# Performance work log

Hardware: AMD Instinct MI355X
Metric: run time of the kernel (lower is better)

## Reference

```python
import math
import jax
import jax.numpy as jnp
from jax import lax
import numpy as np

D_MODEL = 1024
BATCH = 16
SEQ = 4096
DEPTH = 4

HEAD_DIM = 64
GRID_W = 64
EPS = 1e-6
NEG_INF = -1e30

NA_HEADS = 4
NA_KH_MAX = 8
NA_KW = 16

DIL_HEADS = 8
DIL_PATTERNS = ((128, 1), (512, 4), (2048, 16))
DIL_BLK = 128

MLA_HEADS = 4
MLA_Q_LORA = 384
MLA_KV_LORA = 256
MLA_NOPE = 64
MLA_ROPE = 32
MLA_V = 64
MLA_BLK = 128
ROPE_THETA = 10000.0

T5_BUCKETS = 32
T5_MAX_DIST = 1024

D_FF = 2816
CONV_W = 3

D_A = NA_HEADS * HEAD_DIM
D_B = DIL_HEADS * HEAD_DIM
D_C = MLA_HEADS * MLA_V
D_MIX = D_A + D_B + D_C
D_IN = 3 * D_A + 3 * D_B + MLA_Q_LORA + MLA_KV_LORA + MLA_ROPE
N_MOD = 6


def rms_norm(x, g):
    xf = x.astype(jnp.float32)
    y = xf * lax.rsqrt(jnp.mean(xf * xf, axis=-1, keepdims=True) + EPS)
    return (y * g.astype(jnp.float32)).astype(x.dtype)


def rope_tables(seq_len):
    inv_freq = jnp.asarray(ROPE_THETA ** (-np.arange(0, MLA_ROPE, 2, dtype=np.float32) / MLA_ROPE), jnp.float32)
    ang = jnp.arange(seq_len, dtype=jnp.float32)[:, None] * inv_freq[None, :]
    return jnp.cos(ang), jnp.sin(ang)


def apply_rope(x, cos, sin):
    half = x.shape[-1] // 2
    x1, x2 = x[..., :half], x[..., half:]
    c = cos[None, :, None, :].astype(x.dtype)
    s = sin[None, :, None, :].astype(x.dtype)
    return jnp.concatenate([x1 * c - x2 * s, x1 * s + x2 * c], axis=-1)


def neighbourhood_attention(q, k, v, rpb):
    B, S, H, Dh = q.shape
    rows = S // GRID_W
    kh = min(NA_KH_MAX, rows)
    qg = q.reshape(B, rows, GRID_W, H, Dh)
    kg = k.reshape(B, rows, GRID_W, H, Dh)
    vg = v.reshape(B, rows, GRID_W, H, Dh)
    col = np.arange(GRID_W)
    c_start = np.clip(col - NA_KW // 2, 0, GRID_W - NA_KW)
    c_idx = c_start[:, None] + np.arange(NA_KW)[None, :]
    d_col = c_idx - col[:, None] + (NA_KW - 1)
    row = np.arange(rows)
    r_start = np.clip(row - kh // 2, 0, rows - kh)
    d_row = r_start[:, None] + np.arange(kh)[None, :] - row[:, None] + (NA_KH_MAX - 1)
    scale = Dh ** -0.5

    def one_row(args):
        r, r0, dr = args
        q_r = lax.dynamic_index_in_dim(qg, r, axis=1, keepdims=False)
        k_r = lax.dynamic_slice_in_dim(kg, r0, kh, axis=1)[:, :, c_idx]
        v_r = lax.dynamic_slice_in_dim(vg, r0, kh, axis=1)[:, :, c_idx]
        bias = rpb[:, dr[:, None, None], d_col[None, :, :]]
        s = jnp.einsum("bwhd,biwjhd->bhwij", q_r, k_r).astype(jnp.float32) * scale
        s = s + jnp.transpose(bias, (0, 2, 1, 3)).astype(jnp.float32)[None]
        p = jax.nn.softmax(s.reshape(B, H, GRID_W, kh * NA_KW), axis=-1)
        p = p.reshape(B, H, GRID_W, kh, NA_KW).astype(v.dtype)
        return jnp.einsum("bhwij,biwjhd->bwhd", p, v_r)

    out = lax.map(one_row, (jnp.arange(rows, dtype=jnp.int32),
                            jnp.asarray(r_start, jnp.int32),
                            jnp.asarray(d_row, jnp.int32)))
    return jnp.transpose(out, (1, 0, 2, 3, 4)).reshape(B, S, H, Dh)


def t5_bucket(rel):
    nb = T5_BUCKETS // 2
    max_exact = nb // 2
    n = np.abs(rel)
    large = max_exact + (np.log(np.maximum(n, 1) / max_exact)
                         / math.log(T5_MAX_DIST / max_exact) * (nb - max_exact)).astype(np.int64)
    large = np.minimum(large, nb - 1)
    return (np.where(rel > 0, nb, 0) + np.where(n < max_exact, n, large)).astype(np.int32)


def dilated_branch(q, k, v, t5_table, window, dilation):
    B, S, H, Dh = q.shape
    d = dilation
    half = window // (2 * d)
    L = S // d
    nblk = -(-L // DIL_BLK)
    Lp = nblk * DIL_BLK
    kb_len = DIL_BLK + 2 * half

    def residue_major(t):
        return jnp.transpose(t.reshape(B, L, d, H, Dh), (0, 2, 1, 3, 4))

    qr = jnp.pad(residue_major(q), ((0, 0), (0, 0), (0, Lp - L), (0, 0), (0, 0)))
    qr = qr.reshape(B, d, nblk, DIL_BLK, H, Dh)
    kv_pad = ((0, 0), (0, 0), (half, Lp - L + half), (0, 0), (0, 0))
    k_idx = np.arange(nblk)[:, None] * DIL_BLK + np.arange(kb_len)[None, :]
    kr = jnp.take(jnp.pad(residue_major(k), kv_pad), k_idx, axis=2)
    vr = jnp.take(jnp.pad(residue_major(v), kv_pad), k_idx, axis=2)

    a = np.arange(DIL_BLK)[:, None]
    j = np.arange(kb_len)[None, :]
    rel_m = j - half - a
    m_key = np.arange(nblk)[:, None, None] * DIL_BLK + (j - half)[None]
    valid = (np.abs(rel_m) <= half)[None] & (m_key >= 0) & (m_key < L)
    bias = jnp.transpose(t5_table[t5_bucket(rel_m * d)], (2, 0, 1)).astype(jnp.float32)

    s = jnp.einsum("brnqhd,brnkhd->brnhqk", qr, kr).astype(jnp.float32) * (Dh ** -0.5)
    s = jnp.where(valid[None, None, :, None], s + bias, NEG_INF)
    lse = jax.nn.logsumexp(s, axis=-1)
    p = jnp.exp(s - lse[..., None]).astype(v.dtype)
    o = jnp.einsum("brnhqk,brnkhd->brnqhd", p, vr)
    o = o.reshape(B, d, Lp, H, Dh)[:, :, :L]
    o = jnp.transpose(o, (0, 2, 1, 3, 4)).reshape(B, S, H, Dh)
    lse = jnp.transpose(lse, (0, 1, 2, 4, 3)).reshape(B, d, Lp, H)[:, :, :L]
    lse = jnp.transpose(lse, (0, 2, 1, 3)).reshape(B, S, H)
    return o, lse


def dilated_attention(q, k, v, t5_table):
    outs, lses = [], []
    for window, dilation in DIL_PATTERNS:
        o, lse = dilated_branch(q, k, v, t5_table, window, dilation)
        outs.append(o)
        lses.append(lse)
    w = jax.nn.softmax(jnp.stack(lses, axis=0), axis=0)
    mixed = jnp.sum(w[..., None] * jnp.stack(outs, axis=0).astype(jnp.float32), axis=0)
    return mixed.astype(q.dtype)


def latent_attention(c_q, c_kv, k_rope_raw, g_q, g_kv, w_uq, w_ukv, cos, sin):
    B, S, _ = c_q.shape
    q = (rms_norm(c_q, g_q) @ w_uq).reshape(B, S, MLA_HEADS, MLA_NOPE + MLA_ROPE)
    q_nope, q_rope = q[..., :MLA_NOPE], apply_rope(q[..., MLA_NOPE:], cos, sin)
    kv = (rms_norm(c_kv, g_kv) @ w_ukv).reshape(B, S, MLA_HEADS, MLA_NOPE + MLA_V)
    k_nope, v = kv[..., :MLA_NOPE], kv[..., MLA_NOPE:]
    k_rope = apply_rope(k_rope_raw[:, :, None, :], cos, sin)[:, :, 0]
    nb = S // MLA_BLK
    scale = (MLA_NOPE + MLA_ROPE) ** -0.5

    def to_blocks(t):
        return jnp.moveaxis(t.reshape(B, nb, MLA_BLK, MLA_HEADS, t.shape[-1]), 1, 0)

    def one_block(args):
        qn, qr = args
        s = jnp.einsum("bqhd,bkhd->bhqk", qn, k_nope) + jnp.einsum("bqhd,bkd->bhqk", qr, k_rope)
        p = jax.nn.softmax(s.astype(jnp.float32) * scale, axis=-1).astype(v.dtype)
        return jnp.einsum("bhqk,bkhd->bqhd", p, v)

    o = lax.map(one_block, (to_blocks(q_nope), to_blocks(q_rope)))
    return jnp.moveaxis(o, 0, 1).reshape(B, S, MLA_HEADS * MLA_V)


def hybrid_mixer(h, w_in, rpb, t5_table, g_q, g_kv, w_uq, w_ukv, w_out, cos, sin):
    B, S, _ = h.shape
    z = h @ w_in
    bounds = [int(b) for b in np.cumsum([D_A, D_A, D_A, D_B, D_B, D_B, MLA_Q_LORA, MLA_KV_LORA])]
    q_a, k_a, v_a, q_b, k_b, v_b, c_q, c_kv, k_rope_raw = jnp.split(z, bounds, axis=-1)

    def heads(t, n):
        return t.reshape(B, S, n, HEAD_DIM)

    o_a = neighbourhood_attention(heads(q_a, NA_HEADS), heads(k_a, NA_HEADS),
                                  heads(v_a, NA_HEADS), rpb).reshape(B, S, D_A)
    o_b = dilated_attention(heads(q_b, DIL_HEADS), heads(k_b, DIL_HEADS),
                            heads(v_b, DIL_HEADS), t5_table).reshape(B, S, D_B)
    o_c = latent_attention(c_q, c_kv, k_rope_raw, g_q, g_kv, w_uq, w_ukv, cos, sin)
    return jnp.concatenate([o_a, o_b, o_c], axis=-1) @ w_out


def conv_ffn(h, w_up, conv_w, conv_b, w_down):
    S = h.shape[1]
    a, g = jnp.split(h @ w_up, 2, axis=-1)
    pad = CONV_W // 2
    gp = jnp.pad(g, ((0, 0), (pad, pad), (0, 0)))
    gc = conv_b
    for i in range(CONV_W):
        gc = gc + gp[:, i:i + S] * conv_w[i]
    return (jax.nn.gelu(gc) * a) @ w_down


def setup_inputs(seed: int = 0) -> dict:
    key = jax.random.key(seed)
    ks = jax.random.split(key, 20)

    def nrm(k, shape, s):
        return jax.random.normal(k, shape, jnp.float32) * s

    def gain(k, shape):
        return 1.0 + 0.05 * jax.random.normal(k, shape, jnp.float32)

    return {
        "x": nrm(ks[0], (BATCH, SEQ, D_MODEL), 1.0),
        "c": nrm(ks[1], (BATCH, D_MODEL), 1.0),
        "w_ada": nrm(ks[2], (DEPTH, D_MODEL, N_MOD * D_MODEL), 0.5 * D_MODEL ** -0.5),
        "b_ada": nrm(ks[3], (DEPTH, N_MOD * D_MODEL), 0.02),
        "g_pre_mix": gain(ks[4], (DEPTH, D_MODEL)),
        "g_post_mix": gain(ks[5], (DEPTH, D_MODEL)),
        "g_pre_ffn": gain(ks[6], (DEPTH, D_MODEL)),
        "g_post_ffn": gain(ks[7], (DEPTH, D_MODEL)),
        "w_in": nrm(ks[8], (DEPTH, D_MODEL, D_IN), D_MODEL ** -0.5),
        "na_rpb": nrm(ks[9], (DEPTH, NA_HEADS, 2 * NA_KH_MAX - 1, 2 * NA_KW - 1), 0.1),
        "t5_table": nrm(ks[10], (T5_BUCKETS, DIL_HEADS), 0.1),
        "mla_g_q": gain(ks[11], (DEPTH, MLA_Q_LORA)),
        "mla_g_kv": gain(ks[12], (DEPTH, MLA_KV_LORA)),
        "w_uq": nrm(ks[13], (DEPTH, MLA_Q_LORA, MLA_HEADS * (MLA_NOPE + MLA_ROPE)), MLA_Q_LORA ** -0.5),
        "w_ukv": nrm(ks[14], (DEPTH, MLA_KV_LORA, MLA_HEADS * (MLA_NOPE + MLA_V)), MLA_KV_LORA ** -0.5),
        "w_out": nrm(ks[15], (DEPTH, D_MIX, D_MODEL), D_MIX ** -0.5),
        "w_up": nrm(ks[16], (DEPTH, D_MODEL, 2 * D_FF), D_MODEL ** -0.5),
        "conv_w": nrm(ks[17], (DEPTH, CONV_W, D_FF), CONV_W ** -0.5),
        "conv_b": nrm(ks[18], (DEPTH, D_FF), 0.02),
        "w_down": nrm(ks[19], (DEPTH, D_FF, D_MODEL), D_FF ** -0.5),
    }


def reference(x, c, w_ada, b_ada, g_pre_mix, g_post_mix, g_pre_ffn, g_post_ffn, w_in, na_rpb,
              t5_table, mla_g_q, mla_g_kv, w_uq, w_ukv, w_out, w_up, conv_w, conv_b, w_down):
    S = x.shape[1]
    cos, sin = rope_tables(S)
    c_act = jax.nn.silu(c)
    for l in range(DEPTH):
        mod = c_act @ w_ada[l] + b_ada[l]
        sh1, sc1, g1, sh2, sc2, g2 = [m[:, None, :] for m in jnp.split(mod, N_MOD, axis=-1)]
        h = rms_norm(x, g_pre_mix[l]) * (1.0 + sc1) + sh1
        y = hybrid_mixer(h, w_in[l], na_rpb[l], t5_table, mla_g_q[l], mla_g_kv[l],
                         w_uq[l], w_ukv[l], w_out[l], cos, sin)
        x = x + g1 * rms_norm(y, g_post_mix[l])
        h = rms_norm(x, g_pre_ffn[l]) * (1.0 + sc2) + sh2
        y = conv_ffn(h, w_up[l], conv_w[l], conv_b[l], w_down[l])
        x = x + g2 * rms_norm(y, g_post_ffn[l])
    return x
```

## Files before the change

kernel.hip:

```cpp
#include <hip/hip_runtime.h>
#include <hip/hip_cooperative_groups.h>
#include <cstdint>
#include <cstdio>
namespace cg = cooperative_groups;

#define LAS __attribute__((address_space(3)))
typedef unsigned short bf16_t;
typedef short bf16x8 __attribute__((ext_vector_type(8)));
typedef short s16x4 __attribute__((ext_vector_type(4)));
typedef float f32x4 __attribute__((ext_vector_type(4)));
typedef float f32x2 __attribute__((ext_vector_type(2)));
typedef unsigned u32x4 __attribute__((ext_vector_type(4)));
typedef unsigned u32x2 __attribute__((ext_vector_type(2)));
typedef __bf16 bf16x2_t __attribute__((ext_vector_type(2)));

constexpr int DM = 1024, NB = 16, SEQ = 4096, MTOK = NB * SEQ, DEPTH = 4;
constexpr int DIN = 2976, ZLD = 3072, DFF = 2816;
constexpr int ZC_QA = 0, ZC_KA = 256, ZC_VA = 512, ZC_QB = 768, ZC_KB = 1280, ZC_VB = 1792, ZC_CQ = 2304, ZC_CKV = 2688, ZC_KR = 2944;
constexpr float EPS = 1e-6f, LOG2E = 1.4426950408889634f;
constexpr int NTHR = 512, NWAVE = 8;
constexpr int S64 = 160, S96 = 224;

constexpr size_t MiB = 1u << 20;
constexpr size_t WS_MOD = 0;
constexpr size_t WS_BAR = MiB + 768 * 1024;
constexpr size_t WS_ROPE = 2 * MiB;
constexpr size_t WS_RQ = 3 * MiB;
constexpr size_t WS_LUT = 3 * MiB + 512 * 1024;
constexpr size_t WS_LSE = 4 * MiB;
constexpr size_t WS_W = 16 * MiB;
constexpr size_t WL_STRIDE = 26 * MiB;
constexpr size_t WL_IN = 0, WL_OUT = 6 * MiB, WL_UP = 8 * MiB, WL_DOWN = 19 * MiB, WL_UQ = 24 * MiB + 512 * 1024, WL_UKV = 25 * MiB;
constexpr size_t WS_XN = 120 * MiB;
constexpr size_t WS_Z = 248 * MiB;
constexpr size_t WS_Q = 632 * MiB;
constexpr size_t WS_KV = 680 * MiB;
constexpr size_t WS_PART = 744 * MiB;
constexpr size_t WS_G = 248 * MiB;
constexpr size_t WS_HID = 600 * MiB;
constexpr size_t WS_END = 952 * MiB;

__device__ __forceinline__ unsigned pk2(float lo, float hi) { f32x2 v = {lo, hi}; bf16x2_t b = __builtin_convertvector(v, bf16x2_t); return __builtin_bit_cast(unsigned, b); }
__device__ __forceinline__ float bflo(unsigned u) { return __uint_as_float(u << 16); }
__device__ __forceinline__ float bfhi(unsigned u) { return __uint_as_float(u & 0xffff0000u); }
__device__ __forceinline__ float wave_sum(float v) {
#pragma unroll
    for (int o = 1; o < 64; o <<= 1) v += __shfl_xor(v, o);
    return v;
}
__device__ __forceinline__ u32x4 scale_bf8(u32x4 v, float s) {
    u32x4 r;
    r.x = pk2(bflo(v.x) * s, bfhi(v.x) * s); r.y = pk2(bflo(v.y) * s, bfhi(v.y) * s);
    r.z = pk2(bflo(v.z) * s, bfhi(v.z) * s); r.w = pk2(bflo(v.w) * s, bfhi(v.w) * s);
    return r;
}

namespace pg8 {
constexpr int BM = 256, BK = 64, HALF = 128, HTB = HALF * BK * 2, STAGE_BYTES = 8 * HTB, NXCD = 8, WGM = 8;
__device__ __forceinline__ int lds_byte(int r, int c) { const int st = (r >> 4) * 2 + (c >> 5), rr = r & 15, cc = c & 31, ob = rr * 64 + cc * 2; return st * 1024 + (ob ^ (((ob >> 9) & 1) << 5)); }
__device__ __forceinline__ void stage_rc(int b, int& R, int& C) { const int st = b / 1024, sb = b % 1024, swz = sb ^ (((sb >> 9) & 1) << 5); R = (st >> 1) * 16 + swz / 64; C = (st & 1) * 32 + (swz % 64) / 2; }

__device__ __forceinline__ int perm32(int rho) { const int n = rho >> 4, i = rho & 15; return 8 * (i >> 2) + 4 * n + (i & 3); }
struct Unit { int pm, pn; };
struct Gemm { const bf16_t* A; const bf16_t* Bt; int M, N, K, lda; };

struct StaticOrder {
    int nM, nN, nwg, G, c;
    __device__ void init(int M, int N, int G_, int c_) { nM = M / BM; nN = N / BM; nwg = nM * nN; G = G_; c = c_; }
    __device__ bool next(int i, Unit& u) const {
        const long L = (long)i * G + c; if (L >= nwg) return false;
        int wgid = (int)L; { const int q = nwg / NXCD, r = nwg % NXCD, xcd = wgid % NXCD, off = wgid / NXCD; wgid = (xcd < r ? xcd * (q + 1) : r * (q + 1) + (xcd - r) * q) + off; }
        const int nig = WGM * nN, gid = wgid / nig, fm = gid * WGM, gsz = (nM - fm) < WGM ? (nM - fm) : WGM;
        u.pm = fm + ((wgid % nig) % gsz); u.pn = (wgid % nig) / gsz; return true;
    }
};

template <class Epi>
__device__ __forceinline__ void gemm_phase(LAS unsigned char* lds, const Gemm g, const StaticOrder& S, const Epi& E) {
    int tid = threadIdx.x; asm volatile("" : "+v"(tid));
    const int wid = __builtin_amdgcn_readfirstlane(tid >> 6), lane = tid & 63, wr = wid >> 2, wc = wid & 3, fr = lane & 15, fq = lane >> 4;
    const int K = g.K, nt = K / BK, lda = g.lda;
    unsigned voffA[2], voffB[2];
#pragma unroll
    for (int i = 0; i < 2; ++i) { int R, C; stage_rc(tid * 16 + i * 8192, R, C);
        const int Rb = Epi::PERM ? ((R & ~31) + perm32(R & 31)) : R;
        voffA[i] = (unsigned)(R * lda + C) * 2u; voffB[i] = (unsigned)(Rb * K + C) * 2u; }
    const size_t kstep = (size_t)(BK * 2);
    const size_t hstepA = (size_t)HALF * lda * 2, hstepB = (size_t)HALF * K * 2;
    const size_t tstepA = 2 * hstepA, tstepB = 2 * hstepB;
    const unsigned ldsw = (unsigned)wid * 1024u;
    const int aoff = lds_byte(wr * 64 + fr, fq * 8), boff = lds_byte(wc * 32 + fr, fq * 8);
#define PG8_SA(b, h) (((b) * 2 + (h)) * HTB)
#define PG8_SB(b, h) ((4 + (b) * 2 + (h)) * HTB)
#define PG8_STAGE(bufoff, gbase, voff) do { _Pragma("unroll") for (int _i = 0; _i < 2; ++_i) \
        __builtin_amdgcn_global_load_lds((const unsigned*)((const char*)(gbase) + (voff)[_i]), (LAS unsigned*)(lds + (bufoff) + ldsw + _i * 8192), 16, 0, 0); } while (0)
#define PG8_LDA(dst, b, h) do { _Pragma("unroll") for (int m = 0; m < 4; ++m) _Pragma("unroll") for (int k = 0; k < 2; ++k) dst[m][k] = *(const LAS bf16x8*)(lds + PG8_SA(b, h) + aoff + m * 2048 + k * 1024); } while (0)
#define PG8_LDB(dst, b, h) do { _Pragma("unroll") for (int n = 0; n < 2; ++n) _Pragma("unroll") for (int k = 0; k < 2; ++k) dst[n][k] = *(const LAS bf16x8*)(lds + PG8_SB(b, h) + boff + n * 2048 + k * 1024); } while (0)
#define PG8_MMA(ai, bj, At, Bt) do { __builtin_amdgcn_s_setprio(1); _Pragma("unroll") for (int m = 0; m < 4; ++m) _Pragma("unroll") for (int n = 0; n < 2; ++n) _Pragma("unroll") for (int k = 0; k < 2; ++k) \
        acc[ai][bj][m][n] = __builtin_amdgcn_mfma_f32_16x16x32_bf16(Bt[n][k], At[m][k], acc[ai][bj][m][n], 0, 0, 0); __builtin_amdgcn_s_setprio(0); } while (0)
#define PG8_WAIT_V(n) asm volatile("s_waitcnt vmcnt(" #n ")" ::: "memory")
#define PG8_WAIT_L(n) asm volatile("s_waitcnt lgkmcnt(" #n ")" ::: "memory")
#define PG8_BAR __builtin_amdgcn_s_barrier()
#define PG8_SCHED __builtin_amdgcn_sched_barrier(0)
    Unit cur, nxt; int ui = 0;
    if (!S.next(0, cur)) return;
    f32x4 acc[2][2][4][2];
#pragma unroll
    for (int a = 0; a < 2; ++a)
#pragma unroll
        for (int b = 0; b < 2; ++b)
#pragma unroll
            for (int m = 0; m < 4; ++m)
// ... 69 lines not shown
};
struct EpiStore {
    static constexpr bool PERM = true;
    bf16_t* O; int ldc; int ncols; int rope_mode; const float* cosT; const float* sinT;
    __device__ __forceinline__ void operator()(const f32x4 (&acc)[2][2][4][2], const Unit& u, int wr, int wc, int fr, int fq) const {
#pragma unroll
        for (int bj = 0; bj < 2; ++bj) {
            const int cg0 = u.pn * BM + bj * HALF + wc * 32;
            if (cg0 >= ncols) continue;
            const bool rope = (rope_mode == 1) ? (cg0 == ZC_KR) : (rope_mode == 2 ? (((cg0 >> 5) % 3) == 2) : false);
#pragma unroll
            for (int ai = 0; ai < 2; ++ai)
#pragma unroll
                for (int m = 0; m < 4; ++m) {
                    const int row = u.pm * BM + ai * HALF + wr * 64 + m * 16 + fr;
                    f32x4 v0 = acc[ai][bj][m][0], v1 = acc[ai][bj][m][1];
                    if (rope) {
                        const int s = row & (SEQ - 1), ib = 8 * (fq & 1);
                        const f32x4 c0 = *(const f32x4*)(cosT + s * 16 + ib), c1 = *(const f32x4*)(cosT + s * 16 + ib + 4);
                        const f32x4 s0 = *(const f32x4*)(sinT + s * 16 + ib), s1 = *(const f32x4*)(sinT + s * 16 + ib + 4);
                        f32x4 p0, p1;
#pragma unroll
                        for (int e = 0; e < 4; ++e) { p0[e] = __shfl_xor(v0[e], 32); p1[e] = __shfl_xor(v1[e], 32); }
                        if (fq < 2) { v0 = v0 * c0 - p0 * s0; v1 = v1 * c1 - p1 * s1; }
                        else        { v0 = p0 * s0 + v0 * c0; v1 = p1 * s1 + v1 * c1; }
                    }
                    u32x4 w; w.x = pk2(v0[0], v0[1]); w.y = pk2(v0[2], v0[3]); w.z = pk2(v1[0], v1[1]); w.w = pk2(v1[2], v1[3]);
                    *(u32x4*)(O + (size_t)row * ldc + cg0 + 8 * fq) = w;
                }
        }
    }
};

struct EpiGate {
    static constexpr bool PERM = true;
    bf16_t* H; const bf16_t* G; const float* cw; const float* cb;
    __device__ __forceinline__ void operator()(const f32x4 (&acc)[2][2][4][2], const Unit& u, int wr, int wc, int fr, int fq) const {
#pragma unroll
        for (int bj = 0; bj < 2; ++bj) {
            const int col = u.pn * BM + bj * HALF + wc * 32 + 8 * fq;
            f32x4 w0[2], w1[2], w2[2], bb[2];
#pragma unroll
            for (int n = 0; n < 2; ++n) { w0[n] = *(const f32x4*)(cw + col + 4 * n); w1[n] = *(const f32x4*)(cw + DFF + col + 4 * n); w2[n] = *(const f32x4*)(cw + 2 * DFF + col + 4 * n); bb[n] = *(const f32x4*)(cb + col + 4 * n); }
#pragma unroll
            for (int ai = 0; ai < 2; ++ai)
#pragma unroll
                for (int m = 0; m < 4; ++m) {
                    const int row = u.pm * BM + ai * HALF + wr * 64 + m * 16 + fr;
                    const int t = row & (SEQ - 1);
                    const bf16_t* gp = G + (size_t)row * DFF + col;
                    const bool hasm = t > 0, hasn = t < SEQ - 1;
                    u32x4 gm = *(const u32x4*)(gp - (hasm ? DFF : 0));
                    const u32x4 g0 = *(const u32x4*)gp;
                    u32x4 gn = *(const u32x4*)(gp + (hasn ? DFF : 0));
                    const unsigned mm = hasm ? 0xffffffffu : 0u, mn = hasn ? 0xffffffffu : 0u;
                    gm.x &= mm; gm.y &= mm; gm.z &= mm; gm.w &= mm; gn.x &= mn; gn.y &= mn; gn.z &= mn; gn.w &= mn;
                    unsigned ow[4];
#pragma unroll
                    for (int n = 0; n < 2; ++n) {
                        const unsigned m0 = n ? gm.z : gm.x, m1 = n ? gm.w : gm.y, c0 = n ? g0.z : g0.x, c1 = n ? g0.w : g0.y, n0 = n ? gn.z : gn.x, n1 = n ? gn.w : gn.y;
                        const f32x4 fm = {bflo(m0), bfhi(m0), bflo(m1), bfhi(m1)}, f0 = {bflo(c0), bfhi(c0), bflo(c1), bfhi(c1)}, fn = {bflo(n0), bfhi(n0), bflo(n1), bfhi(n1)};
                        const f32x4 gc = bb[n] + fm * w0[n] + f0 * w1[n] + fn * w2[n];
                        const f32x4 a = acc[ai][bj][m][n];
                        float o[4];
#pragma unroll
                        for (int e = 0; e < 4; ++e) {
// ... 111 lines not shown
                v[r][j] = v[r][j] + gt * (yv[j] * rr * gp); }
        }
        if (xout) {
#pragma unroll
            for (int j = 0; j < 4; ++j) *(f32x4*)(xout + ro + 256 * j) = v[r][j];
        }
        if (XN) {
            float ss = 0.f;
#pragma unroll
            for (int j = 0; j < 4; ++j) ss += (v[r][j][0] * v[r][j][0] + v[r][j][1] * v[r][j][1]) + (v[r][j][2] * v[r][j][2] + v[r][j][3] * v[r][j][3]);
            const float rr = rsqrtf(wave_sum(ss) * (1.0f / DM) + EPS);
#pragma unroll
            for (int j = 0; j < 4; ++j) { const f32x4 gp = *(const f32x4*)(gpre + 4 * lane + 256 * j), s1 = *(const f32x4*)(md + sc_off + 4 * lane + 256 * j), s0 = *(const f32x4*)(md + sh_off + 4 * lane + 256 * j);
                const f32x4 h = (v[r][j] * rr * gp) * (s1 + 1.0f) + s0;
                u32x2 w; w.x = pk2(h[0], h[1]); w.y = pk2(h[2], h[3]); *(u32x2*)(XN + ro + 256 * j) = w; }
        }
    }
}

#define XB_TMO      128
#define XB_XCNT(j)  (256  + 64 * (j))
#define XB_XSUB(j)  (1280 + 64 * (j))
#define XB_XGEN(j)  (2304 + 64 * (j))
#define XB_TOP      3328
#define XB_TOPGEN   3392
#define XCD_BAR_WORDS 3456
#define XB_SPIN_CAP (1u << 20)
__device__ __forceinline__ unsigned xb_ld(unsigned* p)              { return __hip_atomic_load(p, __ATOMIC_RELAXED, __HIP_MEMORY_SCOPE_AGENT); }
__device__ __forceinline__ unsigned xb_add(unsigned* p, unsigned v) { return __hip_atomic_fetch_add(p, v, __ATOMIC_RELAXED, __HIP_MEMORY_SCOPE_AGENT); }
__device__ __forceinline__ unsigned xb_xcc_id() { return (unsigned)__builtin_amdgcn_s_getreg((3 << 11) | 20) & 0xFu; }
#define XB_SPIN(cond, bar) do { unsigned _sp = 0; while (cond) { __builtin_amdgcn_s_sleep(1); \
    if ((++_sp & 255u) == 0u) { if (xb_ld(&(bar)[XB_TMO])) break; if (_sp > XB_SPIN_CAP) { atomicAdd(&(bar)[XB_TMO], 1u); break; } } } } while (0)
struct XcdBarrier { unsigned* bar; unsigned x; volatile LAS unsigned* st; };
__device__ __forceinline__ XcdBarrier xcd_barrier_post(unsigned* bar, volatile LAS unsigned* st) {
    XcdBarrier b; b.bar = bar; b.x = xb_xcc_id(); b.st = st;
    if (threadIdx.x == 0) (void)xb_add(&bar[XB_XCNT(b.x)], 1u);
    return b;
}
__device__ __forceinline__ void xcd_barrier_complete(unsigned* bar, unsigned x, unsigned& nloc, unsigned& nx) {
    const unsigned G = gridDim.x * gridDim.y * gridDim.z;
    unsigned sum, cnt, mine, sp = 0u;
    for (;;) {
        sum = 0u; cnt = 0u; mine = 0u;
#pragma unroll
        for (unsigned j = 0; j < 16; ++j) { const unsigned c = xb_ld(&bar[XB_XCNT(j)]); sum += c; cnt += (c > 0u) ? 1u : 0u; mine = (j == x) ? c : mine; }
        if (sum == G) break;
        __builtin_amdgcn_s_sleep(1);
        if ((++sp & 255u) == 0u) { if (xb_ld(&bar[XB_TMO])) break; if (sp > XB_SPIN_CAP) { atomicAdd(&bar[XB_TMO], 1u); break; } }
    }
    nloc = mine > 0u ? mine : 1u; nx = cnt > 0u ? cnt : 1u;
}
__device__ __forceinline__ void xcd_barrier(const XcdBarrier& b) {
    asm volatile("s_waitcnt vmcnt(0)" ::: "memory");
    __syncthreads();
    if (threadIdx.x == 0) {
        unsigned* bar = b.bar; unsigned bx = b.x;
        asm volatile("" : "+s"(bx));
        __builtin_amdgcn_s_waitcnt(0);
        unsigned nloc = b.st[0], nx = b.st[1];
        if (nloc == 0u) { xcd_barrier_complete(bar, bx, nloc, nx); b.st[0] = nloc; b.st[1] = nx; }
        const unsigned old = xb_add(&bar[XB_XSUB(bx)], 1u);
        const unsigned gen = old / nloc;
        if (old + 1u == (gen + 1u) * nloc) {
            __builtin_amdgcn_fence(__ATOMIC_RELEASE, "agent");
            asm volatile("s_waitcnt vmcnt(0)" ::: "memory");
            const unsigned og = xb_add(&bar[XB_TOP], 1u);
            const unsigned tg = og / nx;
            if (og + 1u == (tg + 1u) * nx) xb_add(&bar[XB_TOPGEN], 1u);
            else XB_SPIN(xb_ld(&bar[XB_TOPGEN]) == tg, bar);
            __builtin_amdgcn_fence(__ATOMIC_ACQUIRE, "agent");
            xb_add(&bar[XB_XGEN(bx)], 1u);
            asm volatile("s_waitcnt vmcnt(0)" ::: "memory");
        } else {
            XB_SPIN(xb_ld(&bar[XB_XGEN(bx)]) == gen, bar);
            __builtin_amdgcn_fence(__ATOMIC_ACQUIRE, "agent");
            asm volatile("s_waitcnt vmcnt(0)" ::: "memory");
        }
    }
    __syncthreads();
}

constexpr int LDS_BYTES = 148 * 1024;

__global__ void __launch_bounds__(NTHR, 2) fwd_megakernel(Params P) {
    extern __shared__ __attribute__((aligned(16))) unsigned char lds_raw[];
    LAS unsigned char* lds = (LAS unsigned char*)lds_raw;
    cg::grid_group grid = cg::this_grid();
    volatile LAS unsigned* MISC = (volatile LAS unsigned*)(lds + 3 * 128 * (S96 + S64) + 64);
    if (threadIdx.x < 32) MISC[threadIdx.x] = 0u;
    unsigned* barw = (unsigned*)(P.ws + WS_BAR);
    if (blockIdx.x == 0) for (int i = threadIdx.x; i < XCD_BAR_WORDS; i += NTHR) __hip_atomic_store(barw + i, 0u, __ATOMIC_RELAXED, __HIP_MEMORY_SCOPE_AGENT);
    asm volatile("s_waitcnt vmcnt(0)" ::: "memory");
    __syncthreads();
    grid.sync();
    __builtin_amdgcn_fence(__ATOMIC_ACQUIRE, "agent");
    asm volatile("s_waitcnt vmcnt(0)" ::: "memory");
    const XcdBarrier xbar = xcd_barrier_post(barw, MISC + 8);
#define GSYNC() xcd_barrier(xbar)
    const int G = gridDim.x, bid = blockIdx.x, NGW = G * NWAVE;
#define LOCAL_IDS int tid = threadIdx.x; asm volatile("" : "+v"(tid)); const int lane = tid & 63, wave = __builtin_amdgcn_readfirstlane(tid >> 6), gw = bid * NWAVE + wave; (void)lane; (void)gw;
    unsigned char* ws = P.ws;
    float* modp = (float*)(ws + WS_MOD);
    float* cosT = (float*)(ws + WS_ROPE); float* sinT = cosT + SEQ * 16;
    float* rq = (float*)(ws + WS_RQ); float* rkv = rq + MTOK;
    float* lutg = (float*)(ws + WS_LUT);
    float* lse = (float*)(ws + WS_LSE);
    bf16_t* XN = (bf16_t*)(ws + WS_XN);
    bf16_t* Z = (bf16_t*)(ws + WS_Z);
    bf16_t* QB = (bf16_t*)(ws + WS_Q);
    bf16_t* KVB = (bf16_t*)(ws + WS_KV);
    bf16_t* PART = (bf16_t*)(ws + WS_PART);
    bf16_t* OB = XN;
    bf16_t* YMIX = Z;
    bf16_t* GB = (bf16_t*)(ws + WS_G);
    bf16_t* HID = (bf16_t*)(ws + WS_HID);
    bf16_t* YFFN = XN;

    {
        LOCAL_IDS
        LAS float* scr = (LAS float*)(lds + wave * 16384);
        constexpr int IT_IN = 16 * 93, IT_OUT = 16 * 32, IT_UP = 16 * 176, IT_DOWN = 44 * 32, IT_UQ = 6 * 12, IT_UKV = 4 * 16;
        constexpr int IT_L = IT_IN + IT_OUT + IT_UP + IT_DOWN + IT_UQ + IT_UKV;
        for (int it = gw; it < DEPTH * IT_L; it += NGW) {
            const int l = it / IT_L; int r = it % IT_L;
            unsigned char* wl = ws + WS_W + (size_t)l * WL_STRIDE;
            if (r < IT_IN) { transpose_item(P.in[I_WIN] + (size_t)l * DM * DIN, DM, DIN, (bf16_t*)(wl + WL_IN), nullptr, scr, r, lane); continue; } r -= IT_IN;
            if (r < IT_OUT) { transpose_item(P.in[I_WOUT] + (size_t)l * DM * DM, DM, DM, (bf16_t*)(wl + WL_OUT), nullptr, scr, r, lane); continue; } r -= IT_OUT;
            if (r < IT_UP) { transpose_item(P.in[I_WUP] + (size_t)l * DM * 2 * DFF, DM, 2 * DFF, (bf16_t*)(wl + WL_UP), nullptr, scr, r, lane); continue; } r -= IT_UP;
            if (r < IT_DOWN) { transpose_item(P.in[I_WDOWN] + (size_t)l * DFF * DM, DFF, DM, (bf16_t*)(wl + WL_DOWN), nullptr, scr, r, lane); continue; } r -= IT_DOWN;
            if (r < IT_UQ) { transpose_item(P.in[I_WUQ] + (size_t)l * 384 * 384, 384, 384, (bf16_t*)(wl + WL_UQ), P.in[I_GQ] + l * 384, scr, r, lane); continue; } r -= IT_UQ;
            transpose_item(P.in[I_WUKV] + (size_t)l * 256 * 512, 256, 512, (bf16_t*)(wl + WL_UKV), P.in[I_GKV] + l * 256, scr, r, lane);
        }
        {
// ... 34 lines not shown
                const f32x4 w = *(const f32x4*)(wp + (size_t)k * 6144);
#pragma unroll
                for (int b = 0; b < 16; ++b) accm[b] = accm[b] + w * scr[b * 128 + k];
            }
            asm volatile("s_waitcnt lgkmcnt(0)" ::: "memory");
#pragma unroll
            for (int b = 0; b < 16; ++b) *(LAS f32x4*)(scr + b * 256 + 4 * lane) = accm[b];
            __syncthreads();
            const LAS float* part = (const LAS float*)lds;
#pragma unroll
            for (int j = 0; j < 8; ++j) {
                const int o = tid + NTHR * j, b = o >> 8, n = o & 255;
                float sum = P.in[I_BADA][l * 6144 + nc * 256 + n];
#pragma unroll
                for (int w = 0; w < 8; ++w) sum += part[w * 4096 + o];
                modp[((size_t)l * 16 + b) * 6144 + nc * 256 + n] = sum;
            }
            __syncthreads();
        }
    }
    GSYNC();
    { LOCAL_IDS
    for (int row = gw; row < MTOK; row += 4 * NGW)
        rowwise_rows<4>(row, NGW, P.in[I_X], nullptr, nullptr, 0, modp, nullptr, P.in[I_GPREMIX], 1024, 0, XN, lane);
    }
    GSYNC();

    for (int l = 0; l < DEPTH; ++l) {
        unsigned char* wl = ws + WS_W + (size_t)l * WL_STRIDE;
        const float* modl = modp + (size_t)l * 16 * 6144;
        {
            pg8::Gemm g{XN, (const bf16_t*)(wl + WL_IN), MTOK, ZLD, DM, DM}; pg8::StaticOrder S; S.init(MTOK, ZLD, G, bid);
            pg8::EpiStore E{Z, ZLD, ZLD, 1, cosT, sinT};
            pg8::gemm_phase(lds, g, S, E);
        }
        GSYNC();
        {
            pg8::Gemm g{Z + ZC_CQ, (const bf16_t*)(wl + WL_UQ), MTOK, 512, 384, ZLD}; pg8::StaticOrder S; S.init(MTOK, 512, G, bid);
            pg8::EpiStore E{QB, 384, 384, 2, cosT, sinT};
            pg8::gemm_phase(lds, g, S, E);
        }
        {
            pg8::Gemm g{Z + ZC_CKV, (const bf16_t*)(wl + WL_UKV), MTOK, 512, 256, ZLD}; pg8::StaticOrder S; S.init(MTOK, 512, G, bid);
            pg8::EpiStore16 E{KVB, 512};
            pg8::gemm_phase(lds, g, S, E);
        }
        { LOCAL_IDS
        for (int row0 = gw; row0 < MTOK; row0 += 4 * NGW) {
            u32x4 v0[4], v1[4];
#pragma unroll
            for (int r = 0; r < 4; ++r) { const bf16_t* zr = Z + (size_t)(row0 + r * NGW) * ZLD + ZC_CQ; v0[r] = *(const u32x4*)(zr + 8 * lane);
                v1[r] = (u32x4){0u, 0u, 0u, 0u}; if (lane < 16) v1[r] = *(const u32x4*)(zr + 8 * (lane + 64)); }
#pragma unroll
            for (int r = 0; r < 4; ++r) {
                const u32x4 a = v0[r], c = v1[r];
                const float s0 = bflo(a.x) * bflo(a.x) + bfhi(a.x) * bfhi(a.x) + bflo(a.y) * bflo(a.y) + bfhi(a.y) * bfhi(a.y) + bflo(a.z) * bflo(a.z) + bfhi(a.z) * bfhi(a.z) + bflo(a.w) * bflo(a.w) + bfhi(a.w) * bfhi(a.w);
                const float s1 = bflo(c.x) * bflo(c.x) + bfhi(c.x) * bfhi(c.x) + bflo(c.y) * bflo(c.y) + bfhi(c.y) * bfhi(c.y) + bflo(c.z) * bflo(c.z) + bfhi(c.z) * bfhi(c.z) + bflo(c.w) * bflo(c.w) + bfhi(c.w) * bfhi(c.w);
                float sq = lane < 48 ? s0 : 0.f, sk = (lane < 48 ? 0.f : s0) + s1;
                sq = wave_sum(sq); sk = wave_sum(sk);
                if (lane == 0) { const int row = row0 + r * NGW; rq[row] = rsqrtf(sq * (1.0f / 384.0f) + EPS); rkv[row] = rsqrtf(sk * (1.0f / 256.0f) + EPS); }
            }
        } }
        {
            LOCAL_IDS
            LAS unsigned char* Kl = lds; LAS unsigned char* Vl = lds + 400 * S64; LAS float* biasL = (LAS float*)(lds + 2 * 400 * S64);
            const int i = lane & 15, g4 = lane >> 4, w16 = 16 * wave;
            const int per = (24 * 256 + G - 1) / G, u0 = bid * per, u1 = min(u0 + per, 24 * 256);
            u32x4 pk[6], pvv[6], pq[2][2];
            if (tid < S64) { const u32x4 z4 = {0u, 0u, 0u, 0u}; *(LAS u32x4*)(Kl + 384 * S64 + tid * 16) = z4; *(LAS u32x4*)(Vl + 384 * S64 + tid * 16) = z4; }
            auto decode = [&](int unit, int& p, int& h, int& b, int& r, int& mb, int& dl) {
                const int ph = unit >> 8, rest = unit & 255; p = ph >> 3; h = ph & 7; b = rest >> 4; const int rm = rest & 15;
                dl = 2 * p; const int nmb = 16 >> dl; r = rm / nmb; mb = rm % nmb; };
            auto issue = [&](int unit) {
                int p, h, b, r, mb, dl; decode(unit, p, h, b, r, mb, dl);
                const int L = SEQ >> dl;
                const bf16_t* zb = Z + (size_t)b * SEQ * ZLD + 64 * h;
#pragma unroll
                for (int it = 0; it < 6; ++it) {
// ... 255 lines not shown
#pragma unroll
                    for (int db = 0; db < 4; ++db) { u32x2 w; w.x = pk2(o[0][db][0] * inv, o[0][db][1] * inv); w.y = pk2(o[0][db][2] * inv, o[0][db][3] * inv); *(u32x2*)(op + 16 * db) = w; }
                }
                __syncthreads();
            }
        }
        { LOCAL_IDS
        const int h = lane >> 3;
        for (int row0 = gw; row0 < MTOK; row0 += 4 * NGW) {
            u32x4 pa[4], pb_[4], pc[4]; float l0[4], l1[4], l2[4];
#pragma unroll
            for (int r = 0; r < 4; ++r) { const size_t row = (size_t)(row0 + r * NGW);
                l0[r] = lse[((size_t)0 * MTOK + row) * 8 + h]; l1[r] = lse[((size_t)1 * MTOK + row) * 8 + h]; l2[r] = lse[((size_t)2 * MTOK + row) * 8 + h];
                pa[r] = *(const u32x4*)(PART + ((size_t)0 * MTOK + row) * 512 + 8 * lane);
                pb_[r] = *(const u32x4*)(PART + ((size_t)1 * MTOK + row) * 512 + 8 * lane);
                pc[r] = *(const u32x4*)(PART + ((size_t)2 * MTOK + row) * 512 + 8 * lane); }
#pragma unroll
            for (int r = 0; r < 4; ++r) {
                const float mx = fmaxf(l0[r], fmaxf(l1[r], l2[r]));
                float w0 = __builtin_amdgcn_exp2f(l0[r] - mx), w1 = __builtin_amdgcn_exp2f(l1[r] - mx), w2 = __builtin_amdgcn_exp2f(l2[r] - mx);
                const float inv = 1.0f / (w0 + w1 + w2); w0 *= inv; w1 *= inv; w2 *= inv;
                const u32x4 a = pa[r], bq = pb_[r], cq = pc[r];
                u32x4 o;
                o.x = pk2(w0 * bflo(a.x) + w1 * bflo(bq.x) + w2 * bflo(cq.x), w0 * bfhi(a.x) + w1 * bfhi(bq.x) + w2 * bfhi(cq.x));
                o.y = pk2(w0 * bflo(a.y) + w1 * bflo(bq.y) + w2 * bflo(cq.y), w0 * bfhi(a.y) + w1 * bfhi(bq.y) + w2 * bfhi(cq.y));
                o.z = pk2(w0 * bflo(a.z) + w1 * bflo(bq.z) + w2 * bflo(cq.z), w0 * bfhi(a.z) + w1 * bfhi(bq.z) + w2 * bfhi(cq.z));
                o.w = pk2(w0 * bflo(a.w) + w1 * bflo(bq.w) + w2 * bflo(cq.w), w0 * bfhi(a.w) + w1 * bfhi(bq.w) + w2 * bfhi(cq.w));
                *(u32x4*)(OB + (size_t)(row0 + r * NGW) * DM + 256 + 8 * lane) = o;
            }
        } }
        GSYNC();
        {
            pg8::Gemm g{OB, (const bf16_t*)(wl + WL_OUT), MTOK, DM, DM, DM}; pg8::StaticOrder S; S.init(MTOK, DM, G, bid);
            pg8::EpiStore16 E{YMIX, DM};
            pg8::gemm_phase(lds, g, S, E);
        }
        GSYNC();
        { LOCAL_IDS
        for (int row = gw; row < MTOK; row += 4 * NGW)
            rowwise_rows<4>(row, NGW, (l == 0 ? P.in[I_X] : P.out), YMIX, P.in[I_GPOSTMIX] + l * DM, 2048, modl, P.out, P.in[I_GPREFFN] + l * DM, 4096, 3072, XN, lane);
        }
        GSYNC();
        {
            pg8::Gemm g{XN, (const bf16_t*)(wl + WL_UP) + (size_t)DFF * DM, MTOK, DFF, DM, DM}; pg8::StaticOrder S; S.init(MTOK, DFF, G, bid);
            pg8::EpiStore16 E{GB, DFF};
            pg8::gemm_phase(lds, g, S, E);
        }
        GSYNC();
        {
            pg8::Gemm g{XN, (const bf16_t*)(wl + WL_UP), MTOK, DFF, DM, DM}; pg8::StaticOrder S; S.init(MTOK, DFF, G, bid);
            pg8::EpiGate E{HID, GB, P.in[I_CONVW] + (size_t)l * 3 * DFF, P.in[I_CONVB] + (size_t)l * DFF};
            pg8::gemm_phase(lds, g, S, E);
        }
        GSYNC();
        {
            pg8::Gemm g{HID, (const bf16_t*)(wl + WL_DOWN), MTOK, DM, DFF, DFF}; pg8::StaticOrder S; S.init(MTOK, DM, G, bid);
            pg8::EpiStore16 E{YFFN, DM};
            pg8::gemm_phase(lds, g, S, E);
        }
        GSYNC();
        { LOCAL_IDS
        const int ln = (l + 1 < DEPTH) ? l + 1 : l;
        for (int row = gw; row < MTOK; row += 4 * NGW)
            rowwise_rows<4>(row, NGW, P.out, YFFN, P.in[I_GPOSTFFN] + l * DM, 5120, modl, P.out, P.in[I_GPREMIX] + ln * DM, (ln - l) * 16 * 6144 + 1024, (ln - l) * 16 * 6144, (l + 1 < DEPTH) ? XN : nullptr, lane);
        }
        if (l + 1 < DEPTH) GSYNC();
    }
}

extern "C" void kernel_launch(void* const* d_in, const int* in_sizes, int n_in, void* d_out, int out_size, void* d_ws, size_t ws_size, hipStream_t stream) {
    static int grid_blocks = 0;
    if (grid_blocks == 0) {
        if (n_in != 20 || ws_size < WS_END) { fprintf(stderr, "kernel_launch: unexpected n_in %d or ws_size %zu\n", n_in, ws_size); grid_blocks = -1; return; }
        int dev = 0, cus = 0, per_cu = 0;
        hipGetDevice(&dev);
        hipDeviceGetAttribute(&cus, hipDeviceAttributeMultiprocessorCount, dev);
        if (hipFuncSetAttribute((const void*)fwd_megakernel, hipFuncAttributeMaxDynamicSharedMemorySize, LDS_BYTES) != hipSuccess) fprintf(stderr, "kernel_launch: hipFuncSetAttribute failed\n");
        hipOccupancyMaxActiveBlocksPerMultiprocessor(&per_cu, (const void*)fwd_megakernel, NTHR, LDS_BYTES);
        (void)hipGetLastError();
        if (per_cu < 1) { fprintf(stderr, "kernel_launch: occupancy query gives %d\n", per_cu); per_cu = 1; }
        grid_blocks = cus;
    }
    if (grid_blocks < 0) return;
    Params p{};
    for (int i = 0; i < 20; ++i) p.in[i] = (const float*)d_in[i];
    p.out = (float*)d_out; p.ws = (unsigned char*)d_ws;
    void* args[] = {&p};
    hipError_t e = hipLaunchCooperativeKernel((const void*)fwd_megakernel, dim3(grid_blocks), dim3(NTHR), args, LDS_BYTES, stream);
    if (e != hipSuccess) fprintf(stderr, "cooperative launch failed: %s (grid %d)\n", hipGetErrorString(e), grid_blocks);
}
```

Baseline: 12.33 ms.

## Fuse post-norm residual and pre-norm into output and down-proj GEMM epilogues

The two row-wise passes (post-RMSNorm, gated residual add, next pre-RMSNorm with adaLN modulation) that followed the mixer output projection and the FFN down projection are removed. Their work moves into a new GEMM epilogue. Each 256-row tile's partial sum of squares across the four N-tiles is exchanged through global slots and per-row-block atomic counters with spin waits, which drops two grid barriers and the YMIX/YFFN round trips per layer. The grid is hardcoded to 256 blocks and thread ids come from mbcnt. This risks deadlock if the four N-tiles of a row block are not co-resident, and the spin-wait can time out silently.

```diff
diff --git a/kernel.hip b/kernel.hip
--- a/kernel.hip
+++ b/kernel.hip
@@ -38,11 +38,15 @@
 constexpr size_t WS_PART = 744 * MiB;
 constexpr size_t WS_G = 248 * MiB;
 constexpr size_t WS_HID = 600 * MiB;
-constexpr size_t WS_END = 952 * MiB;
+constexpr size_t WS_XSLOT = 952 * MiB;
+constexpr size_t WS_XCNT = 968 * MiB;
+constexpr size_t WS_END = 969 * MiB;
 
 __device__ __forceinline__ unsigned pk2(float lo, float hi) { f32x2 v = {lo, hi}; bf16x2_t b = __builtin_convertvector(v, bf16x2_t); return __builtin_bit_cast(unsigned, b); }
 __device__ __forceinline__ float bflo(unsigned u) { return __uint_as_float(u << 16); }
 __device__ __forceinline__ float bfhi(unsigned u) { return __uint_as_float(u & 0xffff0000u); }
+__device__ __forceinline__ int flat_tid(int wave_s) { unsigned z = 0u; asm volatile("" : "+v"(z));
+    return wave_s * 64 + (int)__builtin_amdgcn_mbcnt_hi(~0u, __builtin_amdgcn_mbcnt_lo(~0u, z)); }
 __device__ __forceinline__ float wave_sum(float v) {
 #pragma unroll
     for (int o = 1; o < 64; o <<= 1) v += __shfl_xor(v, o);
@@ -76,8 +80,8 @@
 };
 
 template <class Epi>
-__device__ __forceinline__ void gemm_phase(LAS unsigned char* lds, const Gemm g, const StaticOrder& S, const Epi& E) {
-    int tid = threadIdx.x; asm volatile("" : "+v"(tid));
+__device__ __forceinline__ void gemm_phase(LAS unsigned char* lds, const Gemm g, const StaticOrder& S, const Epi& E, int wave_s) {
+    int tid = flat_tid(wave_s); asm volatile("" : "+v"(tid));
     const int wid = __builtin_amdgcn_readfirstlane(tid >> 6), lane = tid & 63, wr = wid >> 2, wc = wid & 3, fr = lane & 15, fq = lane >> 4;
     const int K = g.K, nt = K / BK, lda = g.lda;
     unsigned voffA[2], voffB[2];
@@ -213,6 +217,91 @@
     }
 };
 
+struct EpiNorm {
+    static constexpr bool PERM = true;
+    const float* xin; float* xout; bf16_t* XN;
+    const float* gpost; const float* gpre; const float* modb; int gate_off, sc_off, sh_off;
+    float* slot1; unsigned* cnt1; float* slot2; unsigned* cnt2;
+    LAS unsigned char* xl;
+    __device__ __forceinline__ void rowstat(const f32x4 (&v)[2][2][4][2], const Unit& u, int wr, int wc, int fr, int fq, float* slot, unsigned* cnt) const {
+        LAS float* Pp = (LAS float*)xl; LAS float* S = (LAS float*)(xl + 4096);
+        const int wid = wr * 4 + wc, tid = wid * 64 + fq * 16 + fr;
+#pragma unroll
+        for (int ai = 0; ai < 2; ++ai)
+#pragma unroll
+            for (int m = 0; m < 4; ++m) {
+                float ss = 0.f;
+#pragma unroll
+                for (int bj = 0; bj < 2; ++bj)
+#pragma unroll
+                    for (int n = 0; n < 2; ++n) { const f32x4 x = v[ai][bj][m][n]; ss += (x[0] * x[0] + x[1] * x[1]) + (x[2] * x[2] + x[3] * x[3]); }
+                ss += __shfl_xor(ss, 16); ss += __shfl_xor(ss, 32);
+                if (fq == 0) Pp[(ai * HALF + wr * 64 + m * 16 + fr) * 4 + wc] = ss;
+            }
+        asm volatile("s_waitcnt lgkmcnt(0)" ::: "memory"); __builtin_amdgcn_s_barrier(); asm volatile("" ::: "memory");
+        if (tid < 256) {
+            const float tot = (Pp[tid * 4 + 0] + Pp[tid * 4 + 1]) + (Pp[tid * 4 + 2] + Pp[tid * 4 + 3]);
+            __hip_atomic_store(slot + ((size_t)u.pm * BM + tid) * 4 + u.pn, tot, __ATOMIC_RELAXED, __HIP_MEMORY_SCOPE_AGENT);
+        }
+        asm volatile("s_waitcnt vmcnt(0)" ::: "memory");
+        if (wid < 4 && (tid & 63) == 0) __hip_atomic_fetch_add(cnt + 64 * u.pm, 1u, __ATOMIC_RELAXED, __HIP_MEMORY_SCOPE_AGENT);
+        if (wid == 0) {
+            unsigned sp = 0;
+            while ((unsigned)__builtin_amdgcn_readfirstlane(__hip_atomic_load(cnt + 64 * u.pm, __ATOMIC_RELAXED, __HIP_MEMORY_SCOPE_AGENT)) < 16u) { __builtin_amdgcn_s_sleep(2); if (++sp > (1u << 20)) break; }
+            __builtin_amdgcn_fence(__ATOMIC_ACQUIRE, "agent");
+        }
+        asm volatile("s_waitcnt vmcnt(0) lgkmcnt(0)" ::: "memory"); __builtin_amdgcn_s_barrier(); asm volatile("" ::: "memory");
+        if (tid < 256) {
+            const float* sp4 = slot + ((size_t)u.pm * BM + tid) * 4;
+            const float t0 = __hip_atomic_load(sp4 + 0, __ATOMIC_RELAXED, __HIP_MEMORY_SCOPE_AGENT), t1 = __hip_atomic_load(sp4 + 1, __ATOMIC_RELAXED, __HIP_MEMORY_SCOPE_AGENT);
+            const float t2 = __hip_atomic_load(sp4 + 2, __ATOMIC_RELAXED, __HIP_MEMORY_SCOPE_AGENT), t3 = __hip_atomic_load(sp4 + 3, __ATOMIC_RELAXED, __HIP_MEMORY_SCOPE_AGENT);
+            S[tid] = rsqrtf(((t0 + t1) + (t2 + t3)) * (1.0f / DM) + EPS);
+        }
+        asm volatile("s_waitcnt vmcnt(0) lgkmcnt(0)" ::: "memory"); __builtin_amdgcn_s_barrier(); asm volatile("" ::: "memory");
+    }
+    __device__ __forceinline__ void operator()(f32x4 (&acc)[2][2][4][2], const Unit& u, int wr, int wc, int fr, int fq) const {
+        const LAS float* S = (const LAS float*)(xl + 4096);
+        const float* md = modb + (size_t)(u.pm >> 4) * 6144;
+        rowstat(acc, u, wr, wc, fr, fq, slot1, cnt1);
+#pragma unroll
+        for (int bj = 0; bj < 2; ++bj)
+#pragma unroll
+            for (int n = 0; n < 2; ++n) {
+                const int col = u.pn * BM + bj * HALF + wc * 32 + 8 * fq + 4 * n;
+                const f32x4 gg = *(const f32x4*)(md + gate_off + col) * *(const f32x4*)(gpost + col);
+#pragma unroll
+                for (int ai = 0; ai < 2; ++ai)
+#pragma unroll
+                    for (int m = 0; m < 4; ++m) {
+                        const int rl = ai * HALF + wr * 64 + m * 16 + fr; const size_t off = (size_t)(u.pm * BM + rl) * DM + col;
+                        const f32x4 xv = *(const f32x4*)(xin + off);
+                        const f32x4 xn = xv + gg * (acc[ai][bj][m][n] * S[rl]);
+                        acc[ai][bj][m][n] = xn; *(f32x4*)(xout + off) = xn;
+                    }
+            }
+        if (XN == nullptr) return;
+        asm volatile("s_waitcnt lgkmcnt(0)" ::: "memory"); __builtin_amdgcn_s_barrier(); asm volatile("" ::: "memory");
+        rowstat(acc, u, wr, wc, fr, fq, slot2, cnt2);
+#pragma unroll
+        for (int bj = 0; bj < 2; ++bj) {
+            const int col = u.pn * BM + bj * HALF + wc * 32 + 8 * fq;
+            f32x4 mp[2], sh[2];
+#pragma unroll
+            for (int n = 0; n < 2; ++n) { mp[n] = *(const f32x4*)(gpre + col + 4 * n) * (*(const f32x4*)(md + sc_off + col + 4 * n) + 1.0f); sh[n] = *(const f32x4*)(md + sh_off + col + 4 * n); }
+#pragma unroll
+            for (int ai = 0; ai < 2; ++ai)
+#pragma unroll
+                for (int m = 0; m < 4; ++m) {
+                    const int rl = ai * HALF + wr * 64 + m * 16 + fr; const float r = S[rl];
+                    const f32x4 h0 = (acc[ai][bj][m][0] * r) * mp[0] + sh[0], h1 = (acc[ai][bj][m][1] * r) * mp[1] + sh[1];
+                    u32x4 w; w.x = pk2(h0[0], h0[1]); w.y = pk2(h0[2], h0[3]); w.z = pk2(h1[0], h1[1]); w.w = pk2(h1[2], h1[3]);
+                    *(u32x4*)(XN + (size_t)(u.pm * BM + rl) * DM + col) = w;
+                }
+        }
+        asm volatile("s_waitcnt lgkmcnt(0)" ::: "memory"); __builtin_amdgcn_s_barrier(); asm volatile("" ::: "memory");
+    }
+};
+
 struct EpiGate {
     static constexpr bool PERM = true;
     bf16_t* H; const bf16_t* G; const float* cw; const float* cb;
@@ -390,9 +479,9 @@
 #define XB_SPIN(cond, bar) do { unsigned _sp = 0; while (cond) { __builtin_amdgcn_s_sleep(1); \
     if ((++_sp & 255u) == 0u) { if (xb_ld(&(bar)[XB_TMO])) break; if (_sp > XB_SPIN_CAP) { atomicAdd(&(bar)[XB_TMO], 1u); break; } } } } while (0)
 struct XcdBarrier { unsigned* bar; unsigned x; volatile LAS unsigned* st; };
-__device__ __forceinline__ XcdBarrier xcd_barrier_post(unsigned* bar, volatile LAS unsigned* st) {
+__device__ __forceinline__ XcdBarrier xcd_barrier_post(unsigned* bar, volatile LAS unsigned* st, int wave_s) {
     XcdBarrier b; b.bar = bar; b.x = xb_xcc_id(); b.st = st;
-    if (threadIdx.x == 0) (void)xb_add(&bar[XB_XCNT(b.x)], 1u);
+    if (flat_tid(wave_s) == 0) (void)xb_add(&bar[XB_XCNT(b.x)], 1u);
     return b;
 }
 __device__ __forceinline__ void xcd_barrier_complete(unsigned* bar, unsigned x, unsigned& nloc, unsigned& nx) {
@@ -408,10 +497,10 @@
     }
     nloc = mine > 0u ? mine : 1u; nx = cnt > 0u ? cnt : 1u;
 }
-__device__ __forceinline__ void xcd_barrier(const XcdBarrier& b) {
+__device__ __forceinline__ void xcd_barrier(const XcdBarrier& b, int wave_s) {
     asm volatile("s_waitcnt vmcnt(0)" ::: "memory");
     __syncthreads();
-    if (threadIdx.x == 0) {
+    if (flat_tid(wave_s) == 0) {
         unsigned* bar = b.bar; unsigned bx = b.x;
         asm volatile("" : "+s"(bx));
         __builtin_amdgcn_s_waitcnt(0);
@@ -445,18 +534,21 @@
     LAS unsigned char* lds = (LAS unsigned char*)lds_raw;
     cg::grid_group grid = cg::this_grid();
     volatile LAS unsigned* MISC = (volatile LAS unsigned*)(lds + 3 * 128 * (S96 + S64) + 64);
-    if (threadIdx.x < 32) MISC[threadIdx.x] = 0u;
+    const int wave_s = __builtin_amdgcn_readfirstlane((int)threadIdx.x >> 6);
+    const int tid0 = flat_tid(wave_s);
+    if (tid0 < 32) MISC[tid0] = 0u;
     unsigned* barw = (unsigned*)(P.ws + WS_BAR);
-    if (blockIdx.x == 0) for (int i = threadIdx.x; i < XCD_BAR_WORDS; i += NTHR) __hip_atomic_store(barw + i, 0u, __ATOMIC_RELAXED, __HIP_MEMORY_SCOPE_AGENT);
+    if (blockIdx.x == 0) for (int i = tid0; i < XCD_BAR_WORDS; i += NTHR) __hip_atomic_store(barw + i, 0u, __ATOMIC_RELAXED, __HIP_MEMORY_SCOPE_AGENT);
+    { unsigned* xc = (unsigned*)(P.ws + WS_XCNT); for (int i = blockIdx.x * NTHR + tid0; i < 16 * 256 * 64; i += gridDim.x * NTHR) __hip_atomic_store(xc + i, 0u, __ATOMIC_RELAXED, __HIP_MEMORY_SCOPE_AGENT); }
     asm volatile("s_waitcnt vmcnt(0)" ::: "memory");
     __syncthreads();
     grid.sync();
     __builtin_amdgcn_fence(__ATOMIC_ACQUIRE, "agent");
     asm volatile("s_waitcnt vmcnt(0)" ::: "memory");
-    const XcdBarrier xbar = xcd_barrier_post(barw, MISC + 8);
-#define GSYNC() xcd_barrier(xbar)
+    const XcdBarrier xbar = xcd_barrier_post(barw, MISC + 8, wave_s);
+#define GSYNC() xcd_barrier(xbar, wave_s)
     const int G = gridDim.x, bid = blockIdx.x, NGW = G * NWAVE;
-#define LOCAL_IDS int tid = threadIdx.x; asm volatile("" : "+v"(tid)); const int lane = tid & 63, wave = __builtin_amdgcn_readfirstlane(tid >> 6), gw = bid * NWAVE + wave; (void)lane; (void)gw;
+#define LOCAL_IDS int tid = flat_tid(wave_s); asm volatile("" : "+v"(tid)); const int lane = tid & 63, wave = __builtin_amdgcn_readfirstlane(tid >> 6), gw = bid * NWAVE + wave; (void)lane; (void)gw;
     unsigned char* ws = P.ws;
     float* modp = (float*)(ws + WS_MOD);
     float* cosT = (float*)(ws + WS_ROPE); float* sinT = cosT + SEQ * 16;
@@ -557,18 +649,18 @@
         {
             pg8::Gemm g{XN, (const bf16_t*)(wl + WL_IN), MTOK, ZLD, DM, DM}; pg8::StaticOrder S; S.init(MTOK, ZLD, G, bid);
             pg8::EpiStore E{Z, ZLD, ZLD, 1, cosT, sinT};
-            pg8::gemm_phase(lds, g, S, E);
+            pg8::gemm_phase(lds, g, S, E, wave_s);
         }
         GSYNC();
         {
             pg8::Gemm g{Z + ZC_CQ, (const bf16_t*)(wl + WL_UQ), MTOK, 512, 384, ZLD}; pg8::StaticOrder S; S.init(MTOK, 512, G, bid);
             pg8::EpiStore E{QB, 384, 384, 2, cosT, sinT};
-            pg8::gemm_phase(lds, g, S, E);
+            pg8::gemm_phase(lds, g, S, E, wave_s);
         }
         {
             pg8::Gemm g{Z + ZC_CKV, (const bf16_t*)(wl + WL_UKV), MTOK, 512, 256, ZLD}; pg8::StaticOrder S; S.init(MTOK, 512, G, bid);
             pg8::EpiStore16 E{KVB, 512};
-            pg8::gemm_phase(lds, g, S, E);
+            pg8::gemm_phase(lds, g, S, E, wave_s);
         }
         { LOCAL_IDS
         for (int row0 = gw; row0 < MTOK; row0 += 4 * NGW) {
@@ -890,37 +982,31 @@
         GSYNC();
         {
             pg8::Gemm g{OB, (const bf16_t*)(wl + WL_OUT), MTOK, DM, DM, DM}; pg8::StaticOrder S; S.init(MTOK, DM, G, bid);
-            pg8::EpiStore16 E{YMIX, DM};
-            pg8::gemm_phase(lds, g, S, E);
-        }
-        GSYNC();
-        { LOCAL_IDS
-        for (int row = gw; row < MTOK; row += 4 * NGW)
-            rowwise_rows<4>(row, NGW, (l == 0 ? P.in[I_X] : P.out), YMIX, P.in[I_GPOSTMIX] + l * DM, 2048, modl, P.out, P.in[I_GPREFFN] + l * DM, 4096, 3072, XN, lane);
+            float* xs = (float*)(ws + WS_XSLOT); unsigned* xc = (unsigned*)(ws + WS_XCNT); const int q0 = (l * 2 + 0) * 2;
+            pg8::EpiNorm E{(l == 0 ? P.in[I_X] : P.out), P.out, XN, P.in[I_GPOSTMIX] + l * DM, P.in[I_GPREFFN] + l * DM, modl, 2048, 4096, 3072,
+                           xs + (size_t)q0 * MTOK * 4, xc + (size_t)q0 * 256 * 64, xs + (size_t)(q0 + 1) * MTOK * 4, xc + (size_t)(q0 + 1) * 256 * 64, lds + 131072};
+            pg8::gemm_phase(lds, g, S, E, wave_s);
         }
         GSYNC();
         {
             pg8::Gemm g{XN, (const bf16_t*)(wl + WL_UP) + (size_t)DFF * DM, MTOK, DFF, DM, DM}; pg8::StaticOrder S; S.init(MTOK, DFF, G, bid);
             pg8::EpiStore16 E{GB, DFF};
-            pg8::gemm_phase(lds, g, S, E);
+            pg8::gemm_phase(lds, g, S, E, wave_s);
         }
         GSYNC();
         {
             pg8::Gemm g{XN, (const bf16_t*)(wl + WL_UP), MTOK, DFF, DM, DM}; pg8::StaticOrder S; S.init(MTOK, DFF, G, bid);
             pg8::EpiGate E{HID, GB, P.in[I_CONVW] + (size_t)l * 3 * DFF, P.in[I_CONVB] + (size_t)l * DFF};
-            pg8::gemm_phase(lds, g, S, E);
+            pg8::gemm_phase(lds, g, S, E, wave_s);
         }
         GSYNC();
         {
             pg8::Gemm g{HID, (const bf16_t*)(wl + WL_DOWN), MTOK, DM, DFF, DFF}; pg8::StaticOrder S; S.init(MTOK, DM, G, bid);
-            pg8::EpiStore16 E{YFFN, DM};
-            pg8::gemm_phase(lds, g, S, E);
-        }
-        GSYNC();
-        { LOCAL_IDS
-        const int ln = (l + 1 < DEPTH) ? l + 1 : l;
-        for (int row = gw; row < MTOK; row += 4 * NGW)
-            rowwise_rows<4>(row, NGW, P.out, YFFN, P.in[I_GPOSTFFN] + l * DM, 5120, modl, P.out, P.in[I_GPREMIX] + ln * DM, (ln - l) * 16 * 6144 + 1024, (ln - l) * 16 * 6144, (l + 1 < DEPTH) ? XN : nullptr, lane);
+            float* xs = (float*)(ws + WS_XSLOT); unsigned* xc = (unsigned*)(ws + WS_XCNT); const int q0 = (l * 2 + 1) * 2;
+            const int ln = (l + 1 < DEPTH) ? l + 1 : l;
+            pg8::EpiNorm E{P.out, P.out, (l + 1 < DEPTH) ? XN : nullptr, P.in[I_GPOSTFFN] + l * DM, P.in[I_GPREMIX] + ln * DM, modl, 5120, (ln - l) * 16 * 6144 + 1024, (ln - l) * 16 * 6144,
+                           xs + (size_t)q0 * MTOK * 4, xc + (size_t)q0 * 256 * 64, xs + (size_t)(q0 + 1) * MTOK * 4, xc + (size_t)(q0 + 1) * 256 * 64, lds + 131072};
+            pg8::gemm_phase(lds, g, S, E, wave_s);
         }
         if (l + 1 < DEPTH) GSYNC();
     }
@@ -937,7 +1023,8 @@
         hipOccupancyMaxActiveBlocksPerMultiprocessor(&per_cu, (const void*)fwd_megakernel, NTHR, LDS_BYTES);
         (void)hipGetLastError();
         if (per_cu < 1) { fprintf(stderr, "kernel_launch: occupancy query gives %d\n", per_cu); per_cu = 1; }
-        grid_blocks = cus;
+        grid_blocks = 256;
+        if (cus < 256) fprintf(stderr, "kernel_launch: device has %d CUs, this kernel needs 256\n", cus);
     }
     if (grid_blocks < 0) return;
     Params p{};
```

New measurement: 12.27 ms. No clear change (-0.5%).
